# Optimization experiments

Hardware: AMD Instinct MI355X
Metric: run time of the kernel (lower is better)

Reference implementation:

```python
import math
import jax, jax.numpy as jnp
from jax import lax

D_MODEL = 2048
BATCH = 4
SEQ = 2048
DEPTH = 2

D_FF = 256 * ((8 * D_MODEL // 3 + 255) // 256)
HEAD_DIM = 128
A_HEADS = D_MODEL // (2 * HEAD_DIM)
A_WIDTH = A_HEADS * HEAD_DIM
MOBA_BLOCK = 256
MOBA_TOPK = 3
MOBA_QUERY_BLOCK = 64
ROPE_THETA = 10000.0
G_GROUPS = A_HEADS
G_DIM = HEAD_DIM
G_WIDTH = G_GROUPS * G_DIM
GMLP_CHUNK = 128
AB_IN = 3 * A_WIDTH + 2 * G_WIDTH
AB_MIX = A_WIDTH + G_WIDTH
DN_QK_HEADS = D_MODEL // 128
DN_V_HEADS = 2 * DN_QK_HEADS
DN_HEAD_DIM = 128
DN_QK_WIDTH = DN_QK_HEADS * DN_HEAD_DIM
DN_V_WIDTH = DN_V_HEADS * DN_HEAD_DIM
DN_CONV_DIM = 2 * DN_QK_WIDTH + DN_V_WIDTH
DN_IN = DN_CONV_DIM + DN_V_WIDTH + 2 * DN_V_HEADS
DN_CONV = 4
DN_CHUNK = 64
DEEPNORM_ALPHA = (2 * DEPTH) ** 0.25
DEEPNORM_BETA = (8 * DEPTH) ** -0.25
LN_EPS = 1e-5
RMS_EPS = 1e-6
NEG_INF = -1e30


def layer_norm(x, g, b):
    xf = x.astype(jnp.float32)
    mu = jnp.mean(xf, axis=-1, keepdims=True)
    xc = xf - mu
    var = jnp.mean(xc * xc, axis=-1, keepdims=True)
    y = xc * lax.rsqrt(var + LN_EPS) * g.astype(jnp.float32) + b.astype(jnp.float32)
    return y.astype(x.dtype)


def swiglu(x, w_gate, w_up, w_down):
    return (jax.nn.silu(x @ w_gate) * (x @ w_up)) @ w_down


def rope(x):
    s, d = x.shape[2], x.shape[3]
    half = d // 2
    inv = jnp.exp(-math.log(ROPE_THETA) * jnp.arange(half, dtype=jnp.float32) * (2.0 / d))
    ang = jnp.arange(s, dtype=jnp.float32)[:, None] * inv[None, :]
    cos, sin = jnp.cos(ang), jnp.sin(ang)
    xf = x.astype(jnp.float32)
    x1, x2 = xf[..., :half], xf[..., half:]
    return jnp.concatenate([x1 * cos - x2 * sin, x2 * cos + x1 * sin], axis=-1).astype(x.dtype)


def moba_attention(q, k, v):
    b, h, s, d = q.shape
    nb = -(-s // MOBA_BLOCK)
    pad = nb * MOBA_BLOCK - s
    kp = jnp.pad(k, ((0, 0), (0, 0), (0, pad), (0, 0)))
    vp = jnp.pad(v, ((0, 0), (0, 0), (0, pad), (0, 0)))
    k_blocks = kp.reshape(b, h, nb, MOBA_BLOCK, d)
    v_blocks = vp.reshape(b, h, nb, MOBA_BLOCK, d)
    k_mean = jnp.mean(k_blocks.astype(jnp.float32), axis=3)
    gate = jnp.einsum('bhsd,bhnd->bhsn', q.astype(jnp.float32), k_mean)
    q_blk = jnp.arange(s) // MOBA_BLOCK
    past = jnp.arange(nb)[None, :] < q_blk[:, None]
    gate = jnp.where(past[None, None], gate, NEG_INF)
    n_sel = min(MOBA_TOPK, nb)
    _, sel = lax.top_k(gate, n_sel)
    sel_valid = jnp.arange(n_sel)[None, :] < q_blk[:, None]
    scale = d ** -0.5
    b_idx = jnp.arange(b)[:, None, None, None]
    h_idx = jnp.arange(h)[None, :, None, None]
    qb = MOBA_QUERY_BLOCK

    def attend_block(i):
        start = i * qb
        qi = lax.dynamic_slice_in_dim(q, start, qb, axis=2)
        si = lax.dynamic_slice_in_dim(sel, start, qb, axis=2)
        vi = lax.dynamic_slice_in_dim(sel_valid, start, qb, axis=0)
        qpos = start + jnp.arange(qb)
        kg = k_blocks[b_idx, h_idx, si]
        vg = v_blocks[b_idx, h_idx, si]
        s_sel = jnp.einsum('bhqd,bhqnkd->bhqnk', qi, kg, preferred_element_type=jnp.float32) * scale
        s_sel = jnp.where(vi[None, None, :, :, None], s_sel, NEG_INF).reshape(b, h, qb, n_sel * MOBA_BLOCK)
        own = start // MOBA_BLOCK
        k_own = lax.dynamic_index_in_dim(k_blocks, own, axis=2, keepdims=False)
        v_own = lax.dynamic_index_in_dim(v_blocks, own, axis=2, keepdims=False)
        kpos = own * MOBA_BLOCK + jnp.arange(MOBA_BLOCK)
        s_own = jnp.einsum('bhqd,bhkd->bhqk', qi, k_own, preferred_element_type=jnp.float32) * scale
        s_own = jnp.where((kpos[None, :] <= qpos[:, None])[None, None], s_own, NEG_INF)
        p = jax.nn.softmax(jnp.concatenate([s_sel, s_own], axis=-1), axis=-1).astype(v.dtype)
        p_sel = p[..., :n_sel * MOBA_BLOCK].reshape(b, h, qb, n_sel, MOBA_BLOCK)
        p_own = p[..., n_sel * MOBA_BLOCK:]
        return (jnp.einsum('bhqnk,bhqnkd->bhqd', p_sel, vg)
                + jnp.einsum('bhqk,bhkd->bhqd', p_own, v_own))

    out = lax.map(attend_block, jnp.arange(s // qb))
    return out.transpose(1, 2, 0, 3, 4).reshape(b, h, s, d)


def chunked_spatial_gating(u, v, ln_g, ln_b, w_s, b_s):
    b, s, _ = u.shape
    u = jax.nn.gelu(u).reshape(b, s, G_GROUPS, G_DIM)
    vf = jax.nn.gelu(v).astype(jnp.float32).reshape(b, s, G_GROUPS, G_DIM)
    mu = jnp.mean(vf, axis=-1, keepdims=True)
    vc = vf - mu
    var = jnp.mean(vc * vc, axis=-1, keepdims=True)
    vn = (vc * lax.rsqrt(var + LN_EPS) * ln_g.reshape(G_GROUPS, G_DIM).astype(jnp.float32)
          + ln_b.reshape(G_GROUPS, G_DIM).astype(jnp.float32)).astype(u.dtype)
    vn = vn.reshape(b, s // GMLP_CHUNK, GMLP_CHUNK, G_GROUPS, G_DIM)
    causal = jnp.tril(jnp.ones((GMLP_CHUNK, GMLP_CHUNK), dtype=bool))
    w = jnp.where(causal[None], w_s, jnp.zeros_like(w_s))
    mixed = jnp.einsum('gts,bnsgd->bntgd', w, vn) + b_s.T[None, None, :, :, None]
    return (u * mixed.reshape(b, s, G_GROUPS, G_DIM)).reshape(b, s, G_WIDTH)


def mixer_ab(x, w_in, ln_g, ln_b, w_s, b_s, w_out):
    b, s, _ = x.shape
    hcat = x @ w_in
    q = hcat[..., :A_WIDTH]
    k = hcat[..., A_WIDTH:2 * A_WIDTH]
    v = hcat[..., 2 * A_WIDTH:3 * A_WIDTH]
    gu = hcat[..., 3 * A_WIDTH:3 * A_WIDTH + G_WIDTH]
    gv = hcat[..., 3 * A_WIDTH + G_WIDTH:]
    heads = lambda t: t.reshape(b, s, A_HEADS, HEAD_DIM).transpose(0, 2, 1, 3)
    a_out = moba_attention(rope(heads(q)), rope(heads(k)), heads(v))
    a_out = a_out.transpose(0, 2, 1, 3).reshape(b, s, A_WIDTH)
    g_out = chunked_spatial_gating(gu, gv, ln_g, ln_b, w_s, b_s)
    return jnp.concatenate([a_out, g_out], axis=-1) @ w_out


def causal_conv_silu(x, w):
    kw = w.shape[0]
    s = x.shape[1]
    xp = jnp.pad(x, ((0, 0), (kw - 1, 0), (0, 0)))
    y = xp[:, 0:s] * w[0]
    for j in range(1, kw):
        y = y + xp[:, j:j + s] * w[j]
    return jax.nn.silu(y)


def gated_delta_rule(q, k, v, g, beta):
    b, s, h, dk = q.shape
    dv = v.shape[-1]
    c = DN_CHUNK
    n = s // c

    def to_chunks(t):
        t = t.reshape(b, n, c, h, *t.shape[3:])
        return jnp.swapaxes(jnp.moveaxis(t, 1, 0), 2, 3)

    q, k, v, g, beta = map(to_chunks, (q, k, v, g, beta))
    gc = jnp.cumsum(g, axis=-1)
    incl = jnp.tril(jnp.ones((c, c), dtype=bool))
    strict = jnp.tril(jnp.ones((c, c), dtype=bool), -1)
    decay = jnp.exp(jnp.where(incl, gc[..., :, None] - gc[..., None, :], -jnp.inf))
    kb = k * beta[..., None]
    vb = v * beta[..., None]
    a_low = jnp.where(strict, jnp.einsum('nbhck,nbhek->nbhce', kb, k) * decay, 0.0)
    t_sys = a_low + jnp.eye(c, dtype=a_low.dtype)
    u = lax.linalg.triangular_solve(t_sys, vb, left_side=True, lower=True, unit_diagonal=True)
    w = lax.linalg.triangular_solve(t_sys, kb * jnp.exp(gc)[..., None], left_side=True, lower=True,
                                    unit_diagonal=True)
    attn = jnp.einsum('nbhck,nbhek->nbhce', q, k) * decay
    q_dec = q * jnp.exp(gc)[..., None]
    k_dec = k * jnp.exp(gc[..., -1:] - gc)[..., None]
    g_last = jnp.exp(gc[..., -1])

    def step(state, xs):
        u_c, w_c, qd_c, a_c, kd_c, gl_c = xs
        v_new = u_c - jnp.einsum('bhck,bhkv->bhcv', w_c, state)
        o_c = jnp.einsum('bhck,bhkv->bhcv', qd_c, state) + jnp.einsum('bhce,bhev->bhcv', a_c, v_new)
        state = state * gl_c[..., None, None] + jnp.einsum('bhck,bhcv->bhkv', kd_c, v_new)
        return state, o_c

    state0 = jnp.zeros((b, h, dk, dv), jnp.float32)
    _, o = lax.scan(step, state0, (u, w, q_dec, attn, k_dec, g_last))
    o = jnp.moveaxis(jnp.swapaxes(o, 2, 3), 0, 1)
    return o.reshape(b, s, h, dv)


def mixer_dn(x, w_in, conv_w, a_log, dt_bias, norm_g, w_out):
    b, s, _ = x.shape
    hcat = x @ w_in
    off = DN_CONV_DIM + DN_V_WIDTH
    qkv = causal_conv_silu(hcat[..., :DN_CONV_DIM], conv_w)
    z = hcat[..., DN_CONV_DIM:off]
    bb = hcat[..., off:off + DN_V_HEADS]
    aa = hcat[..., off + DN_V_HEADS:]
    q = qkv[..., :DN_QK_WIDTH].reshape(b, s, DN_QK_HEADS, DN_HEAD_DIM).astype(jnp.float32)
    k = qkv[..., DN_QK_WIDTH:2 * DN_QK_WIDTH].reshape(b, s, DN_QK_HEADS, DN_HEAD_DIM).astype(jnp.float32)
    v = qkv[..., 2 * DN_QK_WIDTH:].reshape(b, s, DN_V_HEADS, DN_HEAD_DIM).astype(jnp.float32)
    q = q * lax.rsqrt(jnp.sum(q * q, axis=-1, keepdims=True) + RMS_EPS) * (DN_HEAD_DIM ** -0.5)
    k = k * lax.rsqrt(jnp.sum(k * k, axis=-1, keepdims=True) + RMS_EPS)
    rep = DN_V_HEADS // DN_QK_HEADS
    q = jnp.repeat(q, rep, axis=2)
    k = jnp.repeat(k, rep, axis=2)
    beta = jax.nn.sigmoid(bb.astype(jnp.float32))
    g = -jnp.exp(a_log.astype(jnp.float32)) * jax.nn.softplus(aa.astype(jnp.float32) + dt_bias.astype(jnp.float32))
    o = gated_delta_rule(q, k, v, g, beta)
    zf = z.reshape(b, s, DN_V_HEADS, DN_HEAD_DIM).astype(jnp.float32)
    o = (o * lax.rsqrt(jnp.mean(o * o, axis=-1, keepdims=True) + RMS_EPS)
         * norm_g.astype(jnp.float32) * jax.nn.silu(zf))
    return o.reshape(b, s, DN_V_WIDTH).astype(x.dtype) @ w_out


def setup_inputs(seed: int = 0) -> dict:
    key = jax.random.key(seed)
    ks = jax.random.split(key, 24)
    f32 = jnp.float32
    ne = (DEPTH + 1) // 2
    no = DEPTH // 2

    def nrm(k, shape, scale):
        return jax.random.normal(k, shape, f32) * scale

    dt = jnp.exp(jax.random.uniform(ks[20], (no, DN_V_HEADS), f32)
                 * (math.log(0.1) - math.log(0.001)) + math.log(0.001))
    dt = jnp.maximum(dt, 1e-4)
    return {
        'x': nrm(ks[0], (BATCH, SEQ, D_MODEL), 1.0),
        'ffn1_w_gate': nrm(ks[1], (DEPTH, D_MODEL, D_FF), D_MODEL ** -0.5),
        'ffn1_w_up': nrm(ks[2], (DEPTH, D_MODEL, D_FF), D_MODEL ** -0.5),
# ... rest of the reference not shown
```

## Files before the change

kernel.hip:

```cpp
#include <hip/hip_runtime.h>
#include <hip/hip_cooperative_groups.h>
#include <cstdio>
#include <cstdint>
namespace cg = cooperative_groups;
namespace pg8 {
#define PG8_LAS __attribute__((address_space(3)))
typedef unsigned short bf16_t;
typedef short bf16x8 __attribute__((ext_vector_type(8)));
typedef float f32x4 __attribute__((ext_vector_type(4)));
typedef unsigned u32x4 __attribute__((ext_vector_type(4)));
constexpr int BM = 256, BK = 64, HALF = 128, HTB = HALF * BK * 2  , STAGE_BYTES = 8 * HTB, NXCD = 8, WGM = 8;

__host__ __device__ __forceinline__ int lds_byte(int r, int c) { const int st = (r >> 4) * 2 + (c >> 5), rr = r & 15, cc = c & 31, ob = rr * 64 + cc * 2; return st * 1024 + (ob ^ (((ob >> 9) & 1) << 5)); }
__host__ __device__ __forceinline__ void stage_rc(int b, int& R, int& C) { const int st = b / 1024, sb = b % 1024, swz = sb ^ (((sb >> 9) & 1) << 5); R = (st >> 1) * 16 + swz / 64; C = (st & 1) * 32 + (swz % 64) / 2; }
__host__ __device__ __forceinline__ int perm32(int rho) { const int n = rho >> 4, i = rho & 15; return 8 * (i >> 2) + 4 * n + (i & 3); }

struct Unit { int pm, pn; };
struct Gemm { const bf16_t* A; const bf16_t* Bt; int M, N, K; };

struct StaticOrder {
    int nM, nN, nwg, G, c;
    __host__ __device__ void init(int M, int N, int G_, int c_) { nM = M / BM; nN = N / BM; nwg = nM * nN; G = G_; c = c_; }
    __host__ __device__ bool next(int i, Unit& u) const {
        const long L = (long)i * G + c; if (L >= nwg) return false;
// ... 107 lines not shown
#define PG8_STAGE(bufoff, gbase, voff) do { _Pragma("unroll") for (int _i = 0; _i < 2; ++_i) \
        __builtin_amdgcn_global_load_lds((const unsigned*)((const char*)(gbase) + (voff)[_i]), (PG8_LAS unsigned*)(lds + (bufoff) + ldsw + _i * 8192), 16, 0, 0); } while (0)
#define PG8_LDA(dst, b, h) do { _Pragma("unroll") for (int m = 0; m < 4; ++m) _Pragma("unroll") for (int k = 0; k < 2; ++k) dst[m][k] = *(const PG8_LAS bf16x8*)(lds + PG8_SA(b, h) + aoff + m * 2048 + k * 1024); } while (0)
#define PG8_LDB(dst, b, h) do { _Pragma("unroll") for (int n = 0; n < 2; ++n) _Pragma("unroll") for (int k = 0; k < 2; ++k) dst[n][k] = *(const PG8_LAS bf16x8*)(lds + PG8_SB(b, h) + boff + n * 2048 + k * 1024); } while (0)
#define PG8_MMA(ai, bj, At, Bt) do { __builtin_amdgcn_s_setprio(1); _Pragma("unroll") for (int m = 0; m < 4; ++m) _Pragma("unroll") for (int n = 0; n < 2; ++n) _Pragma("unroll") for (int k = 0; k < 2; ++k) \
        acc[ai][bj][m][n] = __builtin_amdgcn_mfma_f32_16x16x32_bf16(Bt[n][k], At[m][k], acc[ai][bj][m][n], 0, 0, 0); __builtin_amdgcn_s_setprio(0); } while (0)
#define PG8_WAIT_V(n) asm volatile("s_waitcnt vmcnt(" #n ")" ::: "memory")
#define PG8_WAIT_L(n) asm volatile("s_waitcnt lgkmcnt(" #n ")" ::: "memory")
#define PG8_BAR __builtin_amdgcn_s_barrier()
#define PG8_SCHED __builtin_amdgcn_sched_barrier(0)
    Unit cur, nxt; int ui = 0;
    if (!S.next(0, cur)) return;
    f32x4 acc[2][2][4][2];
#pragma unroll
    for (int a = 0; a < 2; ++a)
#pragma unroll
        for (int b = 0; b < 2; ++b)
#pragma unroll
            for (int m = 0; m < 4; ++m)
#pragma unroll
                for (int n = 0; n < 2; ++n) acc[a][b][m][n] = (f32x4){0.f, 0.f, 0.f, 0.f};
    bf16x8 At[4][2], B0[2][2], B1[2][2];
    const char* cA = (const char*)g.A + (size_t)cur.pm * tstep; const char* cB = (const char*)g.Bt + (size_t)cur.pn * tstep;
    S.a_ready(cur);
    if constexpr (SP2) {
        PG8_STAGE(PG8_SB(0, 0), cB, voffB); PG8_STAGE(PG8_SB(0, 1), cB + hstep, voffB); PG8_STAGE(PG8_SA(0, 0), cA, voffA); PG8_STAGE(PG8_SA(0, 1), cA + hstep, voffA);
        if (wr == 1) PG8_BAR;
        PG8_WAIT_V(2); PG8_BAR;
        PG8_STAGE(PG8_SB(1, 0), cB + kstep, voffB); PG8_STAGE(PG8_SA(1, 0), cA + kstep, voffA); PG8_STAGE(PG8_SB(1, 1), cB + hstep + kstep, voffB);
        PG8_WAIT_V(6); PG8_BAR;
    } else {
        PG8_STAGE(PG8_SB(0, 0), cB, voffB); PG8_STAGE(PG8_SA(0, 0), cA, voffA); PG8_STAGE(PG8_SB(0, 1), cB + hstep, voffB); PG8_STAGE(PG8_SA(0, 1), cA + hstep, voffA);
        if (wr == 1) PG8_BAR;
        PG8_WAIT_V(4); PG8_BAR;
        PG8_STAGE(PG8_SB(1, 0), cB + kstep, voffB); PG8_STAGE(PG8_SA(1, 0), cA + kstep, voffA); PG8_STAGE(PG8_SB(1, 1), cB + hstep + kstep, voffB);
        PG8_WAIT_V(6); PG8_BAR;
    }
    for (;;) {
        const bool has_next = S.next(ui + 1, nxt);
        const char* nA = has_next ? (const char*)g.A + (size_t)nxt.pm * tstep : cA; const char* nB = has_next ? (const char*)g.Bt + (size_t)nxt.pn * tstep : cB;
        for (int t = 0; t < nt; t += 2) {
            const bool last = (t == nt - 2);
            const char* a1 = cA + (size_t)(t + 1) * kstep;
            const char* a2 = last ? nA : cA + (size_t)(t + 2) * kstep; const char* b2 = last ? nB : cB + (size_t)(t + 2) * kstep;
            const char* a3 = a2 + kstep; const char* b3 = b2 + kstep;
            if (last && has_next) S.a_ready(nxt);
            if constexpr (SP2) {
            PG8_LDB(B0, 0, 0); PG8_LDB(B1, 0, 1); PG8_SCHED; PG8_LDA(At, 0, 0); PG8_STAGE(PG8_SA(1, 1), a1 + hstep, voffA);
            PG8_WAIT_V(8); PG8_WAIT_L(0); PG8_BAR; PG8_MMA(0, 0, At, B0); PG8_MMA(0, 1, At, B1); PG8_BAR; PG8_SCHED;
            PG8_LDA(At, 0, 1); PG8_STAGE(PG8_SB(0, 0), b2, voffB); PG8_STAGE(PG8_SB(0, 1), b2 + hstep, voffB); PG8_STAGE(PG8_SA(0, 0), a2, voffA);
            PG8_WAIT_V(8); PG8_WAIT_L(0); PG8_BAR; PG8_MMA(1, 0, At, B0); PG8_MMA(1, 1, At, B1); PG8_BAR; PG8_SCHED;
            PG8_LDB(B0, 1, 0); PG8_LDB(B1, 1, 1); PG8_SCHED; PG8_LDA(At, 1, 0); PG8_STAGE(PG8_SA(0, 1), a2 + hstep, voffA);
            PG8_WAIT_V(8); PG8_WAIT_L(0); PG8_BAR; PG8_MMA(0, 0, At, B0); PG8_MMA(0, 1, At, B1); PG8_BAR; PG8_SCHED;
            PG8_LDA(At, 1, 1); PG8_STAGE(PG8_SB(1, 0), b3, voffB); PG8_STAGE(PG8_SB(1, 1), b3 + hstep, voffB); PG8_STAGE(PG8_SA(1, 0), a3, voffA);
            PG8_WAIT_V(8); PG8_WAIT_L(0); PG8_BAR; PG8_MMA(1, 0, At, B0); PG8_MMA(1, 1, At, B1); PG8_BAR; PG8_SCHED;
            } else {
            PG8_LDB(B0, 0, 0); PG8_SCHED; PG8_LDA(At, 0, 0); PG8_STAGE(PG8_SA(1, 1), a1 + hstep, voffA);
            PG8_WAIT_L(8); PG8_BAR; PG8_WAIT_L(0); PG8_MMA(0, 0, At, B0); PG8_BAR; PG8_SCHED;
            PG8_LDB(B1, 0, 1); PG8_STAGE(PG8_SB(0, 0), b2, voffB);
            PG8_BAR; PG8_WAIT_L(0); PG8_MMA(0, 1, At, B1); PG8_BAR;
            PG8_LDA(At, 0, 1); PG8_STAGE(PG8_SA(0, 0), a2, voffA);
            PG8_BAR; PG8_WAIT_L(0); PG8_MMA(1, 0, At, B0); PG8_BAR; PG8_SCHED;
            PG8_STAGE(PG8_SB(0, 1), b2 + hstep, voffB);
            PG8_WAIT_V(6); PG8_BAR; PG8_MMA(1, 1, At, B1); PG8_BAR;
            PG8_LDB(B0, 1, 0); PG8_SCHED; PG8_LDA(At, 1, 0); PG8_STAGE(PG8_SA(0, 1), a2 + hstep, voffA);
            PG8_WAIT_L(8); PG8_BAR; PG8_WAIT_L(0); PG8_MMA(0, 0, At, B0); PG8_BAR; PG8_SCHED;
            PG8_LDB(B1, 1, 1); PG8_STAGE(PG8_SB(1, 0), b3, voffB);
            PG8_BAR; PG8_WAIT_L(0); PG8_MMA(0, 1, At, B1); PG8_BAR;
            PG8_LDA(At, 1, 1); PG8_STAGE(PG8_SA(1, 0), a3, voffA);
            PG8_BAR; PG8_WAIT_L(0); PG8_MMA(1, 0, At, B0); PG8_BAR; PG8_SCHED;
            PG8_STAGE(PG8_SB(1, 1), b3 + hstep, voffB);
            PG8_WAIT_V(6); PG8_BAR; PG8_MMA(1, 1, At, B1); PG8_BAR;
            }
        }
        if constexpr (ALIGN_EPI) { if (wr == 0) PG8_BAR; }
        if constexpr (!Epi::AFTER_DRAIN) { E(acc, cur, wr, wc, fr, fq); S.done(cur); }
        if (!has_next) break;
#pragma unroll
        for (int a = 0; a < 2; ++a)
#pragma unroll
            for (int b = 0; b < 2; ++b)
#pragma unroll
                for (int m = 0; m < 4; ++m)
#pragma unroll
                    for (int n = 0; n < 2; ++n) acc[a][b][m][n] = (f32x4){0.f, 0.f, 0.f, 0.f};
        cur = nxt; cA = nA; cB = nB; ++ui;
        if constexpr (ALIGN_EPI) { if (wr == 1) PG8_BAR; }
    }
    PG8_WAIT_V(0);
    if constexpr (!ALIGN_EPI) { if (wr == 0) PG8_BAR; }
    PG8_BAR;
    if constexpr (Epi::AFTER_DRAIN) { E.fused(acc, cur, wr, wc, fr, fq, lds, wid, lane); S.done(cur); }
#undef PG8_SA
#undef PG8_SB
#undef PG8_STAGE
#undef PG8_LDA
#undef PG8_LDB
#undef PG8_MMA
#undef PG8_WAIT_V
#undef PG8_WAIT_L
#undef PG8_BAR
#undef PG8_SCHED
}
}
#define LAS __attribute__((address_space(3)))
#define DI __device__ __forceinline__
typedef unsigned short bf16_t;
typedef short bf16x8 __attribute__((ext_vector_type(8)));
typedef float f32x4 __attribute__((ext_vector_type(4)));
typedef float f32x16 __attribute__((ext_vector_type(16)));
typedef unsigned u32x4 __attribute__((ext_vector_type(4)));
typedef unsigned u32x2 __attribute__((ext_vector_type(2)));
using pg8::pk2;

constexpr int NWAVES = 8, NTHREADS = 512;
constexpr int D = 2048, BATCH = 4, SEQ = 2048, M = BATCH * SEQ, DFF = 5632;
constexpr int AB_IN = 5120, DN_IN = 12352, DN_IN_PAD = 12544;
constexpr float ALPHA = 1.41421356237f;
constexpr float LN_EPS = 1e-5f, RMS_EPS = 1e-6f;
constexpr size_t MiB = (size_t)1 << 20;
constexpr size_t WS_L0 = 0;
constexpr size_t WS_WGU1_0 = 0, WS_WD1_0 = 44 * MiB, WS_WGU2_0 = 66 * MiB, WS_WD2_0 = 110 * MiB, WS_WABIN = 132 * MiB, WS_WABOUT = 152 * MiB;
constexpr size_t WS_WGU1_1 = 160 * MiB, WS_WD1_1 = 204 * MiB, WS_WGU2_1 = 226 * MiB, WS_WD2_1 = 270 * MiB, WS_WDNIN = 292 * MiB, WS_WDNOUT = 341 * MiB;
constexpr size_t WS_XB = 357 * MiB;
constexpr size_t WS_BIG = 389 * MiB;
constexpr size_t WS_BA = WS_BIG + 192 * MiB;
constexpr size_t WS_DNX = 585 * MiB;
constexpr size_t WS_QR = WS_DNX, WS_KR = WS_DNX + 16 * MiB, WS_VT = WS_DNX + 32 * MiB, WS_CAT = WS_DNX + 48 * MiB, WS_KMEAN = WS_DNX + 80 * MiB;
constexpr size_t WS_QN = WS_DNX, WS_KN = WS_DNX + 32 * MiB, WS_V = WS_DNX + 64 * MiB, WS_G = WS_DNX + 128 * MiB, WS_BETA = WS_DNX + 129 * MiB;
constexpr size_t WS_OG = WS_L0;
constexpr size_t WS_WIMG = WS_BIG, WS_UIMG = WS_BIG + 64 * MiB;
constexpr size_t WS_AIMG = WS_L0 + 64 * MiB, WS_QIMG = WS_L0 + 96 * MiB, WS_KTIMG = WS_L0 + 128 * MiB;
constexpr size_t WS_GC = 715 * MiB;
constexpr size_t WS_BAR = 717 * MiB, BAR_BYTES = 16384;
constexpr size_t WS_END = 718 * MiB;
constexpr int LDS_BYTES = 147456;

DI float bflo(unsigned u) { return __uint_as_float(u << 16); }
DI float bfhi(unsigned u) { return __uint_as_float(u & 0xffff0000u); }
DI float bf2f(bf16_t h) { return __uint_as_float((unsigned)h << 16); }
DI bf16_t f2bf(float f) { return (bf16_t)(pk2(f, 0.f) & 0xffffu); }
DI float wave_sum(float v) {
#pragma unroll
    for (int o = 1; o < 64; o <<= 1) v += __shfl_xor(v, o);
    return v;
}
DI float gelu_tanh(float x) { const float t = 1.5957691216f * (x + 0.044715f * x * x * x); return x * __builtin_amdgcn_rcpf(1.0f + __expf(-t)); }
DI int crow(int r, int h) { return (r & 3) + 8 * (r >> 2) + 4 * h; }
#define MFMA32(a, b, c) __builtin_amdgcn_mfma_f32_32x32x16_bf16((a), (b), (c), 0, 0, 0)
DI bf16x8 pack8(float a0, float a1, float a2, float a3, float a4, float a5, float a6, float a7) {
    u32x4 p; p.x = pk2(a0, a1); p.y = pk2(a2, a3); p.z = pk2(a4, a5); p.w = pk2(a6, a7); return __builtin_bit_cast(bf16x8, p);
}

DI void tr_tile(const float* __restrict__ W, int K, int N, bf16_t* __restrict__ WT, int k0, int n0, int drow0, LAS float* scr, int lane) {
#pragma unroll 4
    for (int i = 0; i < 16; ++i) { const int kk = 4 * i + (lane >> 4), c4 = (lane & 15) * 4;
        const f32x4 v = *(const f32x4*)(W + (size_t)(k0 + kk) * N + n0 + c4);
        LAS float* s = scr + kk * 65 + c4; s[0] = v.x; s[1] = v.y; s[2] = v.z; s[3] = v.w; }
    asm volatile("s_waitcnt lgkmcnt(0)" ::: "memory");
    const int c = lane & 7;
#pragma unroll
    for (int j = 0; j < 8; ++j) { const int n = (lane >> 3) + 8 * j; const LAS float* s = scr + (8 * c) * 65 + n;
        u32x4 o; o.x = pk2(s[0], s[65]); o.y = pk2(s[2 * 65], s[3 * 65]); o.z = pk2(s[4 * 65], s[5 * 65]); o.w = pk2(s[6 * 65], s[7 * 65]);
        *(u32x4*)(WT + (size_t)(drow0 + n) * K + k0 + 8 * c) = o; }
    asm volatile("s_waitcnt lgkmcnt(0)" ::: "memory");
}
DI void tr_matrix(const float* W, int K, int N, bf16_t* WT, int mode, LAS float* scr, int gw, int ngw, int lane) {
    const int nb = N / 64, items = (K / 64) * nb;
    for (int it = gw; it < items; it += ngw) {
        const int kb = it / nb, n0 = (it % nb) * 64;
        const int drow0 = mode == 0 ? n0 : ((n0 >> 7) * 256 + (n0 & 127) + (mode == 2 ? 128 : 0));
        tr_tile(W, K, N, WT, kb * 64, n0, drow0, scr, lane);
    }
}

struct Args { const float* in[21]; float* out; unsigned char* ws; int ph_lo, ph_hi; };

DI void p0_prologue(const Args& a, LAS unsigned char* lds, int wave, int lane) {
    LAS float* scr = (LAS float*)(lds + wave * 17408);
    const int gw = blockIdx.x * NWAVES + wave, ngw = gridDim.x * NWAVES;
    unsigned char* ws = a.ws;
    const size_t WGU = (size_t)D * DFF;
    for (int l = 0; l < 2; ++l) {
        bf16_t* gu1 = (bf16_t*)(ws + (l ? WS_WGU1_1 : WS_WGU1_0)); bf16_t* d1 = (bf16_t*)(ws + (l ? WS_WD1_1 : WS_WD1_0));
        bf16_t* gu2 = (bf16_t*)(ws + (l ? WS_WGU2_1 : WS_WGU2_0)); bf16_t* d2 = (bf16_t*)(ws + (l ? WS_WD2_1 : WS_WD2_0));
        tr_matrix(a.in[1] + l * WGU, D, DFF, gu1, 1, scr, gw, ngw, lane);
        tr_matrix(a.in[2] + l * WGU, D, DFF, gu1, 2, scr, gw, ngw, lane);
        tr_matrix(a.in[3] + l * WGU, DFF, D, d1, 0, scr, gw, ngw, lane);
        tr_matrix(a.in[4] + l * WGU, D, DFF, gu2, 1, scr, gw, ngw, lane);
        tr_matrix(a.in[5] + l * WGU, D, DFF, gu2, 2, scr, gw, ngw, lane);
        tr_matrix(a.in[6] + l * WGU, DFF, D, d2, 0, scr, gw, ngw, lane);
    }
    tr_matrix(a.in[9], D, AB_IN, (bf16_t*)(ws + WS_WABIN), 0, scr, gw, ngw, lane);
    tr_matrix(a.in[14], D, D, (bf16_t*)(ws + WS_WABOUT), 0, scr, gw, ngw, lane);
    tr_matrix(a.in[15], D, DN_IN, (bf16_t*)(ws + WS_WDNIN), 0, scr, gw, ngw, lane);
    tr_matrix(a.in[20], 4096, D, (bf16_t*)(ws + WS_WDNOUT), 0, scr, gw, ngw, lane);
    { u32x4* p = (u32x4*)((bf16_t*)(ws + WS_WDNIN) + (size_t)DN_IN * D); const int n16 = (DN_IN_PAD - DN_IN) * D / 8;
      for (int i = blockIdx.x * NTHREADS + threadIdx.x; i < n16; i += gridDim.x * NTHREADS) p[i] = (u32x4){0u, 0u, 0u, 0u}; }
    { const f32x4* x4 = (const f32x4*)a.in[0]; u32x2* xb = (u32x2*)(ws + WS_XB); const int n4 = M * D / 4;
      for (int i = blockIdx.x * NTHREADS + threadIdx.x; i < n4; i += gridDim.x * NTHREADS) { const f32x4 v = x4[i]; xb[i] = (u32x2){pk2(v.x, v.y), pk2(v.z, v.w)}; } }
}

DI void ln_phase(float* Y, bf16_t* XB, const float* g, const float* b, int wave, int lane) {
    const int gw = blockIdx.x * NWAVES + wave, ngw = gridDim.x * NWAVES;
    for (int m = gw; m < M; m += ngw) {
        f32x4* yr = (f32x4*)(Y + (size_t)m * D) + lane;
        f32x4 v[8]; float s = 0.f;
#pragma unroll
        for (int j = 0; j < 8; ++j) { v[j] = yr[64 * j]; s += (v[j].x + v[j].y) + (v[j].z + v[j].w); }
        const float mean = wave_sum(s) * (1.f / D); float s2 = 0.f;
#pragma unroll
        for (int j = 0; j < 8; ++j) { v[j] = v[j] - mean; s2 += (v[j].x * v[j].x + v[j].y * v[j].y) + (v[j].z * v[j].z + v[j].w * v[j].w); }
        const float rstd = rsqrtf(wave_sum(s2) * (1.f / D) + LN_EPS);
        u32x2* o8 = (u32x2*)(XB + (size_t)m * D) + lane;
#pragma unroll
        for (int j = 0; j < 8; ++j) { const f32x4 gg = ((const f32x4*)g)[lane + 64 * j], bb = ((const f32x4*)b)[lane + 64 * j];
            const f32x4 o = v[j] * rstd * gg + bb; yr[64 * j] = o; o8[64 * j] = (u32x2){pk2(o.x, o.y), pk2(o.z, o.w)}; }
    }
}

DI void rope_item(const bf16_t* HC, bf16_t* Qr, bf16_t* Kr, bf16_t* Vt, float* kmean, int item, LAS float* red, int tid) {
    const int h = item & 7, blk = (item >> 3) & 7, b = item >> 6, bh = b * 8 + h;
    const int i = tid & 63, rg = tid >> 6;
    const float inv = expf((-9.210340371976184f * (float)i) * 0.015625f);
    float ks0 = 0.f, ks1 = 0.f;
    for (int rr = 0; rr < 32; ++rr) {
        const int pos = blk * 256 + rr * 8 + rg; const size_t row = (size_t)b * SEQ + pos;
        float sn, cs; sincosf((float)pos * inv, &sn, &cs);
        const bf16_t* hp = HC + row * AB_IN + h * 128 + i;
        const float q1 = bf2f(hp[0]), q2 = bf2f(hp[64]), k1 = bf2f(hp[1024]), k2 = bf2f(hp[1024 + 64]);
        const bf16_t v1 = hp[2048], v2 = hp[2048 + 64];
        const float qa = (q1 * cs - q2 * sn) * 0.08838834764831845f, qb = (q2 * cs + q1 * sn) * 0.08838834764831845f;
        const float ka = k1 * cs - k2 * sn, kb = k2 * cs + k1 * sn;
        const size_t o = ((size_t)bh * SEQ + pos) * 128 + i;
        Qr[o] = f2bf(qa); Qr[o + 64] = f2bf(qb); Kr[o] = f2bf(ka); Kr[o + 64] = f2bf(kb);
        ks0 += ka; ks1 += kb;
        Vt[((size_t)bh * 128 + i) * SEQ + pos] = v1; Vt[((size_t)bh * 128 + i + 64) * SEQ + pos] = v2;
    }
    red[rg * 128 + i] = ks0; red[rg * 128 + 64 + i] = ks1;
    __syncthreads();
    if (tid < 128) { float s = 0.f;
#pragma unroll
        for (int g = 0; g < 8; ++g) s += red[g * 128 + tid];
        kmean[((size_t)bh * 8 + blk) * 128 + tid] = s * (1.f / 256.f); }
    __syncthreads();
}

DI void gmlp_item(const bf16_t* HC, const float* lng, const float* lnb, const float* w_s, const float* b_s, bf16_t* CAT, int item, LAS unsigned char* lds, int wave, int lane) {
    const int g = item & 7, c = (item >> 3) & 15, b = item >> 7;
    const size_t row0 = (size_t)b * SEQ + c * 128;
    LAS bf16_t* vnT = (LAS bf16_t*)lds;
    { const float g0 = lng[g * 128 + 2 * lane], g1 = lng[g * 128 + 2 * lane + 1], b0 = lnb[g * 128 + 2 * lane], b1 = lnb[g * 128 + 2 * lane + 1];
      for (int ss = 0; ss < 16; ++ss) { const int s = wave * 16 + ss;
        const unsigned raw = *(const unsigned*)(HC + (row0 + s) * AB_IN + 4096 + g * 128 + 2 * lane);
        const float v0 = gelu_tanh(bflo(raw)), v1 = gelu_tanh(bfhi(raw));
        const float mu = wave_sum(v0 + v1) * (1.f / 128.f); const float d0 = v0 - mu, d1 = v1 - mu;
        const float rstd = rsqrtf(wave_sum(d0 * d0 + d1 * d1) * (1.f / 128.f) + LN_EPS);
        vnT[(2 * lane) * 136 + s] = f2bf(d0 * rstd * g0 + b0); vnT[(2 * lane + 1) * 136 + s] = f2bf(d1 * rstd * g1 + b1); } }
    __syncthreads();
    const int tt = wave >> 1, dh = wave & 1, r32 = lane & 31, hi = lane >> 5;
    f32x16 acc[2];
#pragma unroll
    for (int j = 0; j < 2; ++j)
#pragma unroll
        for (int r = 0; r < 16; ++r) acc[j][r] = 0.f;
    const int t = 32 * tt + r32; const float* wrow = w_s + ((size_t)g * 128 + t) * 128;
    for (int st = 0; st < 2 * (tt + 1); ++st) { const int s0 = 16 * st + 8 * hi;
        const f32x4 w0 = *(const f32x4*)(wrow + s0), w1 = *(const f32x4*)(wrow + s0 + 4);
        const bf16x8 a = pack8(s0 + 0 <= t ? w0.x : 0.f, s0 + 1 <= t ? w0.y : 0.f, s0 + 2 <= t ? w0.z : 0.f, s0 + 3 <= t ? w0.w : 0.f,
                               s0 + 4 <= t ? w1.x : 0.f, s0 + 5 <= t ? w1.y : 0.f, s0 + 6 <= t ? w1.z : 0.f, s0 + 7 <= t ? w1.w : 0.f);
#pragma unroll
        for (int j = 0; j < 2; ++j) { const bf16x8 bv = *(const LAS bf16x8*)(vnT + (32 * (2 * dh + j) + r32) * 136 + s0); acc[j] = MFMA32(a, bv, acc[j]); } }
#pragma unroll
    for (int j = 0; j < 2; ++j) { const int d = 32 * (2 * dh + j) + r32;
#pragma unroll
        for (int r = 0; r < 16; ++r) { const int tq = 32 * tt + crow(r, hi); const size_t row = row0 + tq;
            const float uval = gelu_tanh(bf2f(HC[row * AB_IN + 3072 + g * 128 + d]));
            CAT[row * D + 1024 + g * 128 + d] = f2bf(uval * (acc[j][r] + b_s[g * 128 + tq])); } }
    __syncthreads();
}

DI void moba_wave(const bf16_t* Qr, const bf16_t* Kr, const bf16_t* Vt, const float* kmean, bf16_t* CAT, int bh, int qt, int lane) {
    const int qi = lane & 31, hi = lane >> 5, q0 = qt * 32, own = q0 >> 8, pos = q0 + qi, b = bh >> 3, h = bh & 7;
    bf16x8 qf[8];
    { const bf16_t* qp = Qr + ((size_t)bh * SEQ + pos) * 128 + 8 * hi;
#pragma unroll
      for (int st = 0; st < 8; ++st) qf[st] = *(const bf16x8*)(qp + 16 * st); }
    unsigned selmask = 0u;
    if (own > 0) {
        f32x16 ga;
#pragma unroll
        for (int r = 0; r < 16; ++r) ga[r] = 0.f;
#pragma unroll
        for (int st = 0; st < 8; ++st) { bf16x8 a = (bf16x8){0, 0, 0, 0, 0, 0, 0, 0};
            if (qi < 8) { const float* kp = kmean + ((size_t)bh * 8 + qi) * 128 + 16 * st + 8 * hi; const f32x4 k0 = *(const f32x4*)kp, k1 = *(const f32x4*)(kp + 4);
                a = pack8(k0.x, k0.y, k0.z, k0.w, k1.x, k1.y, k1.z, k1.w); }
            ga = MFMA32(a, qf[st], ga); }
        float g[8];
#pragma unroll
        for (int r = 0; r < 4; ++r) { const float mine = ga[r], other = __shfl_xor(mine, 32); g[r] = hi ? other : mine; g[4 + r] = hi ? mine : other; }
        const int nsel = own < 3 ? own : 3;
#pragma unroll
        for (int j = 0; j < 8; ++j) { int rank = 0;
#pragma unroll
            for (int i2 = 0; i2 < 8; ++i2) if (i2 != j) rank += (i2 < own && (g[i2] > g[j] || (g[i2] == g[j] && i2 < j))) ? 1 : 0;
            if (j < own && rank < nsel) selmask |= 1u << j; }
    }
    f32x16 o[4];
#pragma unroll
    for (int dt = 0; dt < 4; ++dt)
#pragma unroll
        for (int r = 0; r < 16; ++r) o[dt][r] = 0.f;
    float mrun = -INFINITY, lrun = 0.f;
    for (int j = 0; j <= own; ++j) {
        const bool act = (j == own) || ((selmask >> j) & 1u);
        if (__ballot(act) == 0ull) continue;
        const int nkt = (j == own) ? ((q0 & 255) >> 5) + 1 : 8;
        for (int kt = 0; kt < nkt; ++kt) {
            const int key0 = j * 256 + kt * 32;
            f32x16 s;
#pragma unroll
            for (int r = 0; r < 16; ++r) s[r] = 0.f;
            const bf16_t* kp = Kr + ((size_t)bh * SEQ + key0 + qi) * 128 + 8 * hi;
#pragma unroll
            for (int st = 0; st < 8; ++st) s = MFMA32(*(const bf16x8*)(kp + 16 * st), qf[st], s);
            float mt = -INFINITY;
#pragma unroll
            for (int r = 0; r < 16; ++r) { const int key = key0 + crow(r, hi); const bool ok = act && (j < own || key <= pos); s[r] = ok ? s[r] : -INFINITY; mt = fmaxf(mt, s[r]); }
            mt = fmaxf(mt, __shfl_xor(mt, 32));
            const float mnew = fmaxf(mrun, mt), muse = (mnew == -INFINITY) ? 0.f : mnew;
            const float alpha = __expf(mrun - muse);
            float ls = 0.f;
#pragma unroll
            for (int r = 0; r < 16; ++r) { s[r] = __expf(s[r] - muse); ls += s[r]; }
            lrun = lrun * alpha + ls; mrun = mnew;
#pragma unroll
            for (int dt = 0; dt < 4; ++dt)
#pragma unroll
                for (int r = 0; r < 16; ++r) o[dt][r] *= alpha;
#pragma unroll
            for (int sp = 0; sp < 2; ++sp) {
                const bf16x8 pb = pack8(s[8 * sp], s[8 * sp + 1], s[8 * sp + 2], s[8 * sp + 3], s[8 * sp + 4], s[8 * sp + 5], s[8 * sp + 6], s[8 * sp + 7]);
#pragma unroll
                for (int dt = 0; dt < 4; ++dt) { const bf16_t* vp = Vt + ((size_t)bh * 128 + 32 * dt + qi) * SEQ + key0 + 16 * sp + 4 * hi;
                    const u32x2 lo = *(const u32x2*)vp, hh = *(const u32x2*)(vp + 8);
                    const bf16x8 a = __builtin_bit_cast(bf16x8, (u32x4){lo.x, lo.y, hh.x, hh.y});
                    o[dt] = MFMA32(a, pb, o[dt]); }
            }
        }
    }
    const float ltot = lrun + __shfl_xor(lrun, 32), inv = 1.0f / ltot;
    bf16_t* op = CAT + ((size_t)b * SEQ + pos) * D + h * 128;
#pragma unroll
    for (int dt = 0; dt < 4; ++dt)
#pragma unroll
        for (int g4 = 0; g4 < 4; ++g4) { const int d = 32 * dt + 8 * g4 + 4 * hi;
            *(u32x2*)(op + d) = (u32x2){pk2(o[dt][4 * g4] * inv, o[dt][4 * g4 + 1] * inv), pk2(o[dt][4 * g4 + 2] * inv, o[dt][4 * g4 + 3] * inv)}; }
}

DI float sum16(float v) {
    v += __shfl_xor(v, 1); v += __shfl_xor(v, 2); v += __shfl_xor(v, 4); v += __shfl_xor(v, 8); return v;
}
DI void unpack8(const u32x4 r, float (&x)[8]) { x[0] = bflo(r.x); x[1] = bfhi(r.x); x[2] = bflo(r.y); x[3] = bfhi(r.y); x[4] = bflo(r.z); x[5] = bfhi(r.z); x[6] = bflo(r.w); x[7] = bfhi(r.w); }
DI void dnp_phase(const bf16_t* QKraw, const bf16_t* Vraw, const float* BA, const float* conv_w, const float* a_log, const float* dt_bias,
                  bf16_t* QN, bf16_t* KN, bf16_t* V, float* G, float* BETA, int wave, int lane) {
    const int gw = blockIdx.x * NWAVES + wave, ngw = gridDim.x * NWAVES;
    const int rs = lane >> 4, c8 = (lane & 15) * 8;
    for (int it = gw; it < BATCH * 64 * 32; it += ngw) {
        const int rc = it & 31, hs = (it >> 5) & 63, b = it >> 11;
        const int ch = hs * 128 + c8;
        float w[4][8];
#pragma unroll
        for (int j = 0; j < 4; ++j) { const f32x4 a = *(const f32x4*)(conv_w + j * 8192 + ch), c = *(const f32x4*)(conv_w + j * 8192 + ch + 4);
            w[j][0] = a.x; w[j][1] = a.y; w[j][2] = a.z; w[j][3] = a.w; w[j][4] = c.x; w[j][5] = c.y; w[j][6] = c.z; w[j][7] = c.w; }
        const bf16_t* src = hs < 32 ? QKraw + ch : Vraw + (ch - 4096);
        const int t0 = rc * 64 + rs * 16;
        u32x4 raw[19];
#pragma unroll
        for (int j = 0; j < 19; ++j) { const int t = t0 - 3 + j; raw[j] = (u32x4){0u, 0u, 0u, 0u}; if (t >= 0) raw[j] = *(const u32x4*)(src + ((size_t)b * SEQ + t) * 4096); }
        float xa[8], xb[8], xc[8], xd[8];
        unpack8(raw[0], xa); unpack8(raw[1], xb); unpack8(raw[2], xc);
#pragma unroll
        for (int tt = 0; tt < 16; ++tt) { const size_t row = (size_t)b * SEQ + t0 + tt;
            unpack8(raw[tt + 3], xd);
            float y[8]; float ss = 0.f;
#pragma unroll
            for (int i = 0; i < 8; ++i) { y[i] = pg8::silu_f(xa[i] * w[0][i] + xb[i] * w[1][i] + xc[i] * w[2][i] + xd[i] * w[3][i]); ss += y[i] * y[i]; xa[i] = xb[i]; xb[i] = xc[i]; xc[i] = xd[i]; }
            float sc = 1.0f;
            if (hs < 32) { sc = rsqrtf(sum16(ss) + RMS_EPS) * (hs < 16 ? 0.08838834764831845f : 1.0f); }
            u32x4 o; o.x = pk2(y[0] * sc, y[1] * sc); o.y = pk2(y[2] * sc, y[3] * sc); o.z = pk2(y[4] * sc, y[5] * sc); o.w = pk2(y[6] * sc, y[7] * sc);
            bf16_t* dst = hs < 16 ? QN + row * 2048 + ch : (hs < 32 ? KN + row * 2048 + (ch - 2048) : V + row * 4096 + (ch - 4096));
            *(u32x4*)dst = o; }
    }
    for (int i = blockIdx.x * NTHREADS + threadIdx.x; i < M * 32; i += gridDim.x * NTHREADS) { const int row = i >> 5, h = i & 31;
        const float bb = BA[(size_t)row * 64 + h], aa = BA[(size_t)row * 64 + 32 + h];
        BETA[i] = 1.0f / (1.0f + expf(-bb));
        const float x = aa + dt_bias[h]; const float sp = x > 20.f ? x : log1pf(expf(x));
        G[i] = -expf(a_log[h]) * sp; }
}

#define PACKS(x, s) pack8((x)[8 * (s)], (x)[8 * (s) + 1], (x)[8 * (s) + 2], (x)[8 * (s) + 3], (x)[8 * (s) + 4], (x)[8 * (s) + 5], (x)[8 * (s) + 6], (x)[8 * (s) + 7])
constexpr int DW_STRIDE = 18432;
constexpr int DW_A00 = 0, DW_A11 = 4608, DW_A10 = 9216, DW_TT0 = 11776, DW_T11 = 14336, DW_GC = 16896, DW_BT = 17152;
constexpr int DW_TB = 0, DW_X = 9216, DW_X2 = 13824;
#define LDSW() asm volatile("s_waitcnt lgkmcnt(0)" ::: "memory")
DI void dna_wave(const bf16_t* QN, const bf16_t* KN, const bf16_t* V, const float* G, const float* BETA,
                 bf16_t* Wimg, bf16_t* Uimg, bf16_t* Aimg, bf16_t* Qimg, bf16_t* KTimg, float* EGt, float* DKt, int item, LAS unsigned char* wl, int lane) {
    asm volatile("" : "+v"(lane));
    const int hv = item & 31, n = (item >> 5) & 31, b = item >> 10, hk = hv >> 1, r32 = lane & 31, hi = lane >> 5;
    int itemv = item; asm volatile("" : "+v"(itemv));
    const size_t row0 = (size_t)(itemv >> 10) * SEQ + ((itemv >> 5) & 31) * 64;
    const int itemk = ((itemv >> 10) * 32 + ((itemv >> 5) & 31)) * 16 + ((itemv & 31) >> 1);
    LAS float* A00 = (LAS float*)(wl + DW_A00); LAS float* A11 = (LAS float*)(wl + DW_A11);
    LAS bf16_t* A10b = (LAS bf16_t*)(wl + DW_A10); LAS bf16_t* TT0 = (LAS bf16_t*)(wl + DW_TT0); LAS bf16_t* T11 = (LAS bf16_t*)(wl + DW_T11);
    LAS float* gcs = (LAS float*)(wl + DW_GC); LAS float* bts = (LAS float*)(wl + DW_BT);
    float gx = G[(row0 + lane) * 32 + hv];
#pragma unroll
    for (int o = 1; o < 64; o <<= 1) { const float t = __shfl_up(gx, o); if (lane >= o) gx += t; }
    const float mybeta = BETA[(row0 + lane) * 32 + hv], myeg = __expf(gx);
    gcs[lane] = gx; bts[lane] = mybeta;
    { const float gl = __shfl(gx, 63); const int c5 = lane & 31, ti = (((lane >> 5) * 2 + ((c5 >> 2) & 1)) * 16) + (c5 & 3) + 4 * (c5 >> 3);
      EGt[(size_t)itemv * 64 + ti] = myeg; DKt[(size_t)itemv * 64 + ti] = __expf(gl - gx); }
    bf16x8 kf[2][8], qf[2][8];
    { const bf16_t* kp = KN + (row0 + r32) * 2048 + hk * 128 + 8 * hi; const bf16_t* qp = QN + (row0 + r32) * 2048 + hk * 128 + 8 * hi;
#pragma unroll
      for (int t2 = 0; t2 < 2; ++t2)
#pragma unroll
          for (int st = 0; st < 8; ++st) { kf[t2][st] = *(const bf16x8*)(kp + (size_t)t2 * 32 * 2048 + 16 * st); qf[t2][st] = *(const bf16x8*)(qp + (size_t)t2 * 32 * 2048 + 16 * st); } }
    LDSW();
#pragma unroll
    for (int tl = 0; tl < 3; ++tl) { const int ct = tl == 0 ? 0 : 1, et = tl == 1 ? 1 : 0;
        f32x16 acc;
#pragma unroll
        for (int r = 0; r < 16; ++r) acc[r] = 0.f;
#pragma unroll
        for (int st = 0; st < 8; ++st) acc = MFMA32(kf[ct][st], kf[et][st], acc);
        const int e = 32 * et + r32; const float ge = gcs[e];
#pragma unroll
        for (int r = 0; r < 16; ++r) { const int cl = crow(r, hi), c = 32 * ct + cl; const float val = (e < c) ? bts[c] * acc[r] * __expf(gcs[c] - ge) : 0.f;
            if (tl == 0) A00[cl * 36 + r32] = val; else if (tl == 1) A11[cl * 36 + r32] = val; else A10b[cl * 40 + r32] = f2bf(val); } }
#pragma unroll
    for (int tl = 0; tl < 3; ++tl) { const int et = tl == 2 ? 1 : 0, ct = tl == 0 ? 0 : 1;
        f32x16 acc;
#pragma unroll
        for (int r = 0; r < 16; ++r) acc[r] = 0.f;
#pragma unroll
        for (int st = 0; st < 8; ++st) acc = MFMA32(kf[et][st], qf[ct][st], acc);
        const int c = 32 * ct + r32; const float gcc = gcs[c];
#pragma unroll
        for (int r = 0; r < 16; ++r) { const int e = 32 * et + crow(r, hi); acc[r] = (e <= c) ? acc[r] * __expf(gcc - gcs[e]) : 0.f; }
#pragma unroll
        for (int s = 0; s < 2; ++s) *(u32x4*)(Aimg + ((((size_t)itemv * 4 + ct * 2 + et) * 2 + s) * 512 + lane * 8)) = __builtin_bit_cast(u32x4, PACKS(acc, s)); }
    if ((hv & 1) == 0) {
#pragma unroll 1
        for (int ct = 0; ct < 2; ++ct)
#pragma unroll
            for (int kt = 0; kt < 4; ++kt)
#pragma unroll
                for (int s = 0; s < 2; ++s) { const bf16_t* sp = QN + (row0 + 32 * ct + r32) * 2048 + hk * 128 + 32 * kt + 16 * s + 4 * hi;
                    const u32x2 lo = *(const u32x2*)sp, hh = *(const u32x2*)(sp + 8);
                    *(u32x4*)(Qimg + ((((size_t)itemk * 8 + ct * 4 + kt) * 2 + s) * 512 + lane * 8)) = (u32x4){lo.x, lo.y, hh.x, hh.y}; } }
    LDSW();
    float T[32];
    { const LAS float* Ab = hi ? A11 : A00;
#pragma unroll
      for (int i = 0; i < 32; ++i) { float acc = (i == r32) ? 1.f : 0.f;
#pragma unroll
          for (int q = 0; q < (i + 3) / 4; ++q) { const f32x4 a4 = *(const LAS f32x4*)(Ab + i * 36 + 4 * q);
              if (4 * q + 0 < i) acc -= a4.x * T[4 * q + 0];
              if (4 * q + 1 < i) acc -= a4.y * T[4 * q + 1];
              if (4 * q + 2 < i) acc -= a4.z * T[4 * q + 2];
              if (4 * q + 3 < i) acc -= a4.w * T[4 * q + 3]; }
          T[i] = acc; } }
    if (hi) {
#pragma unroll
        for (int i = 0; i < 32; ++i) T11[i * 40 + r32] = f2bf(T[i]);
    } else {
#pragma unroll
        for (int q = 0; q < 4; ++q) *(LAS u32x4*)(TT0 + r32 * 40 + 8 * q) = __builtin_bit_cast(u32x4, pack8(T[8 * q], T[8 * q + 1], T[8 * q + 2], T[8 * q + 3], T[8 * q + 4], T[8 * q + 5], T[8 * q + 6], T[8 * q + 7]));
    }
    LDSW();
    f32x16 Xa, Ya;
#pragma unroll
    for (int r = 0; r < 16; ++r) { Xa[r] = 0.f; Ya[r] = 0.f; }
#pragma unroll
    for (int s = 0; s < 2; ++s) Xa = MFMA32(*(const LAS bf16x8*)(A10b + r32 * 40 + 16 * s + 8 * hi), *(const LAS bf16x8*)(TT0 + r32 * 40 + 16 * s + 8 * hi), Xa);
#pragma unroll
    for (int s = 0; s < 2; ++s) { const LAS bf16_t* tp = T11 + r32 * 40 + 16 * s + 4 * hi; const u32x2 lo = *(const LAS u32x2*)tp, hh = *(const LAS u32x2*)(tp + 8);
        Ya = MFMA32(__builtin_bit_cast(bf16x8, (u32x4){lo.x, lo.y, hh.x, hh.y}), PACKS(Xa, s), Ya); }
    LDSW();
    LAS bf16_t* Tb = (LAS bf16_t*)(wl + DW_TB); LAS bf16_t* X = (LAS bf16_t*)(wl + DW_X); LAS bf16_t* X2 = (LAS bf16_t*)(wl + DW_X2);
    if (hi) {
#pragma unroll
        for (int i = 0; i < 32; ++i) Tb[(32 + i) * 72 + 32 + r32] = f2bf(T[i]);
    } else {
#pragma unroll
        for (int i = 0; i < 32; ++i) Tb[i * 72 + r32] = f2bf(T[i]);
    }
#pragma unroll
    for (int r = 0; r < 16; ++r) Tb[(32 + crow(r, hi)) * 72 + r32] = f2bf(-Ya[r]);
    LDSW();
    const float be = mybeta, bg = mybeta * myeg;
#pragma unroll 1
    for (int vt = 0; vt < 4; ++vt) {
        { const bf16_t* vp = V + (row0 + lane) * 4096 + hv * 128 + 32 * vt;
#pragma unroll
          for (int q = 0; q < 4; ++q) { const u32x4 rv = *(const u32x4*)(vp + 8 * q); float x[8]; unpack8(rv, x);
#pragma unroll
              for (int i = 0; i < 8; ++i) X[(8 * q + i) * 72 + lane] = f2bf(x[i] * be); } }
        LDSW();
#pragma unroll
        for (int ct = 0; ct < 2; ++ct) { f32x16 acc;
#pragma unroll
            for (int r = 0; r < 16; ++r) acc[r] = 0.f;
#pragma unroll
            for (int es = 0; es < 4; ++es) if (es < 2 * (ct + 1)) acc = MFMA32(*(const LAS bf16x8*)(Tb + (32 * ct + r32) * 72 + 16 * es + 8 * hi), *(const LAS bf16x8*)(X + r32 * 72 + 16 * es + 8 * hi), acc);
            bf16_t* dst = Uimg + (((size_t)itemv * 4 + vt) * 2 + ct) * 1024 + lane * 16;
#pragma unroll
            for (int s = 0; s < 2; ++s) *(u32x4*)(dst + 8 * s) = __builtin_bit_cast(u32x4, PACKS(acc, s)); }
        LDSW();
    }
#pragma unroll 1
    for (int kt = 0; kt < 4; ++kt) {
        { const bf16_t* kp = KN + (row0 + lane) * 2048 + hk * 128 + 32 * kt;
#pragma unroll
          for (int q = 0; q < 4; ++q) { const u32x4 rv = *(const u32x4*)(kp + 8 * q); float x[8]; unpack8(rv, x); const unsigned rw[4] = {rv.x, rv.y, rv.z, rv.w};
#pragma unroll
              for (int i = 0; i < 8; ++i) { X[(8 * q + i) * 72 + lane] = f2bf(x[i] * bg); X2[(8 * q + i) * 72 + lane] = (bf16_t)((i & 1) ? (rw[i >> 1] >> 16) : (rw[i >> 1] & 0xffffu)); } } }
        LDSW();
#pragma unroll
        for (int ct = 0; ct < 2; ++ct) { f32x16 acc;
#pragma unroll
            for (int r = 0; r < 16; ++r) acc[r] = 0.f;
#pragma unroll
            for (int es = 0; es < 4; ++es) if (es < 2 * (ct + 1)) acc = MFMA32(*(const LAS bf16x8*)(X + r32 * 72 + 16 * es + 8 * hi), *(const LAS bf16x8*)(Tb + (32 * ct + r32) * 72 + 16 * es + 8 * hi), acc);
#pragma unroll
            for (int r = 0; r < 16; ++r) acc[r] = -acc[r];
#pragma unroll
            for (int s = 0; s < 2; ++s) *(u32x4*)(Wimg + ((((size_t)itemv * 8 + ct * 4 + kt) * 2 + s) * 512 + lane * 8)) = __builtin_bit_cast(u32x4, PACKS(acc, s)); }
        if ((hv & 1) == 0) {
#pragma unroll
            for (int ct = 0; ct < 2; ++ct)
#pragma unroll
                for (int s = 0; s < 2; ++s) { const LAS bf16_t* sp = X2 + r32 * 72 + 32 * ct + 16 * s + 4 * hi; const u32x2 lo = *(const LAS u32x2*)sp, hh = *(const LAS u32x2*)(sp + 8);
                    *(u32x4*)(KTimg + ((((size_t)itemk * 8 + kt * 2 + ct) * 2 + s) * 512 + lane * 8)) = (u32x4){lo.x, lo.y, hh.x, hh.y}; } }
        LDSW();
    }
}

DI f32x16 ld_img16(const bf16_t* p) { const u32x4 a = *(const u32x4*)p, b = *(const u32x4*)(p + 8); f32x16 v;
    v[0] = bflo(a.x); v[1] = bfhi(a.x); v[2] = bflo(a.y); v[3] = bfhi(a.y); v[4] = bflo(a.z); v[5] = bfhi(a.z); v[6] = bflo(a.w); v[7] = bfhi(a.w);
    v[8] = bflo(b.x); v[9] = bfhi(b.x); v[10] = bflo(b.y); v[11] = bfhi(b.y); v[12] = bflo(b.z); v[13] = bfhi(b.z); v[14] = bflo(b.w); v[15] = bfhi(b.w); return v; }
#define LDF(p) (((const bf16x8*)(p))[lane])
#define DNB_FENCE asm volatile("" ::: "memory")
// ... 239 lines not shown
```

Baseline: 3.774 ms.

## Store MoBA K/V in MFMA-fragment order and prefetch next key tile

The RoPE pass now writes K and transposed V in a pre-swizzled layout, so each lane of the MoBA attention loop can load whole bf16x8 MFMA operands with one coalesced vector load. The attention loop is flattened into a walk over the active blocks only, and it prefetches the next tile's K and V fragments into registers while the current tile's softmax and PV MFMAs run. This targets strided, partly scalar global loads and load latency in the attention inner loop. In exchange it raises register pressure (16 extra bf16x8 fragments), makes the RoPE stores scattered, and issues one redundant reload on the last tile.

```diff
diff --git a/kernel.hip b/kernel.hip
--- a/kernel.hip
+++ b/kernel.hip
@@ -283,6 +283,7 @@
     u32x4 p; p.x = pk2(a0, a1); p.y = pk2(a2, a3); p.z = pk2(a4, a5); p.w = pk2(a6, a7); return __builtin_bit_cast(bf16x8, p);
 }
 
+#define PACKS(x, s) pack8((x)[8 * (s)], (x)[8 * (s) + 1], (x)[8 * (s) + 2], (x)[8 * (s) + 3], (x)[8 * (s) + 4], (x)[8 * (s) + 5], (x)[8 * (s) + 6], (x)[8 * (s) + 7])
 DI void tr_tile(const float* __restrict__ W, int K, int N, bf16_t* __restrict__ WT, int k0, int n0, int drow0, LAS float* scr, int lane) {
 #pragma unroll 4
     for (int i = 0; i < 16; ++i) { const int kk = 4 * i + (lane >> 4), c4 = (lane & 15) * 4;
@@ -364,9 +365,14 @@
         const float qa = (q1 * cs - q2 * sn) * 0.08838834764831845f, qb = (q2 * cs + q1 * sn) * 0.08838834764831845f;
         const float ka = k1 * cs - k2 * sn, kb = k2 * cs + k1 * sn;
         const size_t o = ((size_t)bh * SEQ + pos) * 128 + i;
-        Qr[o] = f2bf(qa); Qr[o + 64] = f2bf(qb); Kr[o] = f2bf(ka); Kr[o + 64] = f2bf(kb);
+        Qr[o] = f2bf(qa); Qr[o + 64] = f2bf(qb);
         ks0 += ka; ks1 += kb;
-        Vt[((size_t)bh * 128 + i) * SEQ + pos] = v1; Vt[((size_t)bh * 128 + i + 64) * SEQ + pos] = v2;
+        { const size_t kb0 = (((size_t)bh * 64 + (pos >> 5)) * 8) * 512 + (size_t)(pos & 31) * 8;
+          Kr[kb0 + (size_t)(i >> 4) * 512 + ((i >> 3) & 1) * 256 + (i & 7)] = f2bf(ka);
+          Kr[kb0 + (size_t)((i + 64) >> 4) * 512 + (((i + 64) >> 3) & 1) * 256 + (i & 7)] = f2bf(kb); }
+        { const size_t vb0 = (((size_t)bh * 64 + (pos >> 5)) * 4) * 1024 + (size_t)((pos >> 4) & 1) * 512 + ((pos >> 2) & 1) * 256 + (((pos >> 3) & 1) * 4 + (pos & 3));
+          Vt[vb0 + (size_t)(i >> 5) * 1024 + (i & 31) * 8] = v1;
+          Vt[vb0 + (size_t)((i + 64) >> 5) * 1024 + (i & 31) * 8] = v2; }
     }
     red[rg * 128 + i] = ks0; red[rg * 128 + 64 + i] = ks1;
     __syncthreads();
@@ -443,42 +449,50 @@
 #pragma unroll
         for (int r = 0; r < 16; ++r) o[dt][r] = 0.f;
     float mrun = -INFINITY, lrun = 0.f;
-    for (int j = 0; j <= own; ++j) {
+    unsigned amask = 1u << own;
+#pragma unroll
+    for (int j = 0; j < 8; ++j) if (j < own && __ballot((selmask >> j) & 1u) != 0ull) amask |= 1u << j;
+    const int nkt_own = ((q0 & 255) >> 5) + 1;
+    const bf16x8* Kb = (const bf16x8*)Kr + (size_t)bh * 64 * 8 * 64 + lane;
+    const bf16x8* Vb = (const bf16x8*)Vt + (size_t)bh * 64 * 8 * 64 + lane;
+    int j = __builtin_ctz(amask), kt = 0;
+    bf16x8 kfr[8], vfr[8];
+    { const int T = j * 8 + kt;
+#pragma unroll
+      for (int st = 0; st < 8; ++st) { kfr[st] = Kb[(T * 8 + st) * 64]; vfr[st] = Vb[(T * 8 + st) * 64]; } }
+    while (j >= 0) {
+        const int key0 = j * 256 + kt * 32;
         const bool act = (j == own) || ((selmask >> j) & 1u);
-        if (__ballot(act) == 0ull) continue;
-        const int nkt = (j == own) ? ((q0 & 255) >> 5) + 1 : 8;
-        for (int kt = 0; kt < nkt; ++kt) {
-            const int key0 = j * 256 + kt * 32;
-            f32x16 s;
-#pragma unroll
-            for (int r = 0; r < 16; ++r) s[r] = 0.f;
-            const bf16_t* kp = Kr + ((size_t)bh * SEQ + key0 + qi) * 128 + 8 * hi;
-#pragma unroll
-            for (int st = 0; st < 8; ++st) s = MFMA32(*(const bf16x8*)(kp + 16 * st), qf[st], s);
-            float mt = -INFINITY;
-#pragma unroll
-            for (int r = 0; r < 16; ++r) { const int key = key0 + crow(r, hi); const bool ok = act && (j < own || key <= pos); s[r] = ok ? s[r] : -INFINITY; mt = fmaxf(mt, s[r]); }
-            mt = fmaxf(mt, __shfl_xor(mt, 32));
-            const float mnew = fmaxf(mrun, mt), muse = (mnew == -INFINITY) ? 0.f : mnew;
-            const float alpha = __expf(mrun - muse);
-            float ls = 0.f;
-#pragma unroll
-            for (int r = 0; r < 16; ++r) { s[r] = __expf(s[r] - muse); ls += s[r]; }
-            lrun = lrun * alpha + ls; mrun = mnew;
-#pragma unroll
-            for (int dt = 0; dt < 4; ++dt)
-#pragma unroll
-                for (int r = 0; r < 16; ++r) o[dt][r] *= alpha;
-#pragma unroll
-            for (int sp = 0; sp < 2; ++sp) {
-                const bf16x8 pb = pack8(s[8 * sp], s[8 * sp + 1], s[8 * sp + 2], s[8 * sp + 3], s[8 * sp + 4], s[8 * sp + 5], s[8 * sp + 6], s[8 * sp + 7]);
-#pragma unroll
-                for (int dt = 0; dt < 4; ++dt) { const bf16_t* vp = Vt + ((size_t)bh * 128 + 32 * dt + qi) * SEQ + key0 + 16 * sp + 4 * hi;
-                    const u32x2 lo = *(const u32x2*)vp, hh = *(const u32x2*)(vp + 8);
-                    const bf16x8 a = __builtin_bit_cast(bf16x8, (u32x4){lo.x, lo.y, hh.x, hh.y});
-                    o[dt] = MFMA32(a, pb, o[dt]); }
-            }
-        }
+        f32x16 s;
+#pragma unroll
+        for (int r = 0; r < 16; ++r) s[r] = 0.f;
+#pragma unroll
+        for (int st = 0; st < 8; ++st) s = MFMA32(kfr[st], qf[st], s);
+        int j2 = j, kt2 = kt + 1;
+        if (kt2 >= (j == own ? nkt_own : 8)) { kt2 = 0; const unsigned rem = amask & ~((2u << j) - 1u); j2 = rem ? __builtin_ctz(rem) : -1; }
+        const int T2 = (j2 < 0 ? j : j2) * 8 + (j2 < 0 ? kt : kt2);
+#pragma unroll
+        for (int st = 0; st < 8; ++st) kfr[st] = Kb[(T2 * 8 + st) * 64];
+        float mt = -INFINITY;
+#pragma unroll
+        for (int r = 0; r < 16; ++r) { const int key = key0 + crow(r, hi); const bool ok = act && (j < own || key <= pos); s[r] = ok ? s[r] : -INFINITY; mt = fmaxf(mt, s[r]); }
+        mt = fmaxf(mt, __shfl_xor(mt, 32));
+        const float mnew = fmaxf(mrun, mt), muse = (mnew == -INFINITY) ? 0.f : mnew;
+        const float alpha = __expf(mrun - muse);
+        float ls = 0.f;
+#pragma unroll
+        for (int r = 0; r < 16; ++r) { s[r] = __expf(s[r] - muse); ls += s[r]; }
+        lrun = lrun * alpha + ls; mrun = mnew;
+#pragma unroll
+        for (int dt = 0; dt < 4; ++dt)
+#pragma unroll
+            for (int r = 0; r < 16; ++r) o[dt][r] *= alpha;
+        { const bf16x8 pb0 = PACKS(s, 0), pb1 = PACKS(s, 1);
+#pragma unroll
+          for (int dt = 0; dt < 4; ++dt) { o[dt] = MFMA32(vfr[2 * dt], pb0, o[dt]); o[dt] = MFMA32(vfr[2 * dt + 1], pb1, o[dt]); } }
+#pragma unroll
+        for (int st = 0; st < 8; ++st) vfr[st] = Vb[(T2 * 8 + st) * 64];
+        j = j2; kt = kt2;
     }
     const float ltot = lrun + __shfl_xor(lrun, 32), inv = 1.0f / ltot;
     bf16_t* op = CAT + ((size_t)b * SEQ + pos) * D + h * 128;
@@ -530,7 +544,6 @@
         G[i] = -expf(a_log[h]) * sp; }
 }
 
-#define PACKS(x, s) pack8((x)[8 * (s)], (x)[8 * (s) + 1], (x)[8 * (s) + 2], (x)[8 * (s) + 3], (x)[8 * (s) + 4], (x)[8 * (s) + 5], (x)[8 * (s) + 6], (x)[8 * (s) + 7])
 constexpr int DW_STRIDE = 18432;
 constexpr int DW_A00 = 0, DW_A11 = 4608, DW_A10 = 9216, DW_TT0 = 11776, DW_T11 = 14336, DW_GC = 16896, DW_BT = 17152;
 constexpr int DW_TB = 0, DW_X = 9216, DW_X2 = 13824;
```

After: 3.687 ms. 2.3% less time.
